# Optimization experiments

Measured on AMD Instinct MI355X. Metric: run time of the kernel, lower is better.

Reference implementation:

```python
import jax, jax.numpy as jnp
from jax import lax
import numpy as np

D_MODEL = 4096
BATCH = 2
SEQ = 8192
DEPTH = 2
DEC_BATCH = 8
DEC_SEQ = 16

CHUNK = 64
D_MIX = D_MODEL
D_A = D_MIX // 2
D_B = D_MIX - D_A
HEAD_DIM = 128
H_A = D_A // HEAD_DIM
LRU_BLOCK = 128
H_B = D_B // LRU_BLOCK
CONV_W = 4
LRU_C = 8.0
D_FF = 4 * D_MODEL
N_IN = 4 * D_A + 2 * H_A + 2 * D_B
SPLITS = (3 * D_A, 4 * D_A, 4 * D_A + H_A, 4 * D_A + 2 * H_A, 4 * D_A + 2 * H_A + D_B)
EPS = 1e-6


def _rmsnorm(x, w):
    xf = x.astype(jnp.float32)
    y = xf * lax.rsqrt(jnp.mean(xf * xf, axis=-1, keepdims=True) + EPS)
    return (y * w.astype(jnp.float32)).astype(x.dtype)


def _l2norm(x):
    xf = x.astype(jnp.float32)
    return xf * lax.rsqrt(jnp.sum(xf * xf, axis=-1, keepdims=True) + EPS)


def _causal_conv(x, prev, w):
    L = x.shape[1]
    xp = jnp.concatenate([prev.astype(x.dtype), x], axis=1)
    y = xp[:, 0:L] * w[0]
    for j in range(1, CONV_W):
        y = y + xp[:, j:j + L] * w[j]
    return y, xp[:, L:]


def _gated_delta_rule(q, k, v, g, beta, s0):
    B, L, H, K = q.shape
    V = v.shape[-1]
    pad = (-L) % CHUNK
    n = (L + pad) // CHUNK

    def blocks(t):
        t = jnp.pad(t, [(0, 0), (0, pad)] + [(0, 0)] * (t.ndim - 2))
        t = jnp.swapaxes(t, 1, 2)
        return t.reshape((B, H, n, CHUNK) + t.shape[3:])

    qc, kc, vc, gc, bc = blocks(q), blocks(k), blocks(v), blocks(g), blocks(beta)
    G = jnp.cumsum(gc, axis=-1)
    idx = jnp.arange(CHUNK)
    causal = idx[:, None] >= idx[None, :]
    strict = idx[:, None] > idx[None, :]
    diff = G[..., :, None] - G[..., None, :]
    decay = jnp.where(causal, jnp.exp(jnp.where(causal, diff, 0.0)), 0.0)
    kb = kc * bc[..., None]
    a_mat = jnp.where(strict, jnp.einsum('bhnik,bhnjk->bhnij', kb, kc) * decay, 0.0)
    rhs = jnp.concatenate([vc * bc[..., None], kb * jnp.exp(G)[..., None]], axis=-1)
    lhs = jnp.eye(CHUNK, dtype=jnp.float32) + a_mat
    sol = lax.linalg.triangular_solve(lhs, rhs, left_side=True, lower=True)
    u, w = sol[..., :V], sol[..., V:]
    qk = jnp.einsum('bhnik,bhnjk->bhnij', qc, kc) * decay
    qg = qc * jnp.exp(G)[..., None]
    kd = kc * jnp.exp(G[..., -1:] - G)[..., None]
    glast = jnp.exp(G[..., -1])

    def step(S, xs):
        u_i, w_i, qk_i, qg_i, kd_i, gl_i = xs
        v_new = u_i - jnp.einsum('bhck,bhkv->bhcv', w_i, S)
        o_i = jnp.einsum('bhck,bhkv->bhcv', qg_i, S) + jnp.einsum('bhij,bhjv->bhiv', qk_i, v_new)
        S = S * gl_i[..., None, None] + jnp.einsum('bhck,bhcv->bhkv', kd_i, v_new)
        return S, o_i

    xs = (jnp.moveaxis(u, 2, 0), jnp.moveaxis(w, 2, 0), jnp.moveaxis(qk, 2, 0),
          jnp.moveaxis(qg, 2, 0), jnp.moveaxis(kd, 2, 0), jnp.moveaxis(glast, 2, 0))
    s_final, o = lax.scan(step, s0, xs)
    o = jnp.moveaxis(o, 0, 2).reshape(B, H, n * CHUNK, V)[:, :, :L]
    return jnp.swapaxes(o, 1, 2), s_final


def _lru_scan(a, b, h0):
    b = b.at[:, 0].add(a[:, 0] * h0)

    def combine(lhs, rhs):
        a_l, b_l = lhs
        a_r, b_r = rhs
        return a_r * a_l, a_r * b_l + b_r

    _, h = lax.associative_scan(combine, (a, b), axis=1)
    return h, h[:, -1]


def _layer(x, conv_d, s_d, conv_l, h_l, p):
    B, L, _ = x.shape
    f32 = jnp.float32
    xn = _rmsnorm(x, p['w_norm_mix'])
    proj = xn @ p['w_in']
    qkv, z, b_logit, a_logit, xl, yl = jnp.split(proj, SPLITS, axis=-1)

    qkv_c, conv_d_new = _causal_conv(qkv, conv_d, p['w_conv_delta'])
    qkv_c = jax.nn.silu(qkv_c).reshape(B, L, 3, H_A, HEAD_DIM)
    q = _l2norm(qkv_c[:, :, 0]) * (HEAD_DIM ** -0.5)
    k = _l2norm(qkv_c[:, :, 1])
    v = qkv_c[:, :, 2].astype(f32)
    beta = jax.nn.sigmoid(b_logit.astype(f32))
    g = -jnp.exp(p['a_log'].astype(f32)) * jax.nn.softplus(a_logit.astype(f32) + p['dt_bias'].astype(f32))
    o, s_d_new = _gated_delta_rule(q, k, v, g, beta, s_d.astype(f32))
    o = _rmsnorm(o, p['w_norm_delta']) * jax.nn.silu(z.astype(f32).reshape(B, L, H_A, HEAD_DIM))
    delta_out = o.reshape(B, L, D_A).astype(x.dtype)

    xc, conv_l_new = _causal_conv(xl, conv_l, p['w_conv_lru'])
    xc = (xc + p['b_conv_lru']).astype(f32).reshape(B, L, H_B, LRU_BLOCK)
    gate_r = jax.nn.sigmoid(jnp.einsum('blhi,hij->blhj', xc, p['w_gate_a'].astype(f32))
                            + p['b_gate_a'].astype(f32).reshape(H_B, LRU_BLOCK))
    gate_i = jax.nn.sigmoid(jnp.einsum('blhi,hij->blhj', xc, p['w_gate_x'].astype(f32))
                            + p['b_gate_x'].astype(f32).reshape(H_B, LRU_BLOCK))
    log_a = -LRU_C * gate_r * jax.nn.softplus(-p['lam'].astype(f32).reshape(H_B, LRU_BLOCK))
    a = jnp.exp(log_a)
    b_in = jnp.sqrt(-jnp.expm1(2.0 * log_a)) * gate_i * xc
    h, h_last = _lru_scan(a.reshape(B, L, D_B), b_in.reshape(B, L, D_B), h_l.astype(f32))
    lru_out = _rmsnorm(jax.nn.gelu(yl.astype(f32)) * h, p['w_norm_lru']).astype(x.dtype)

    x = x + jnp.concatenate([delta_out, lru_out], axis=-1) @ p['w_out']
    hid = jax.nn.relu(_rmsnorm(x, p['w_norm_mlp']) @ p['w_mlp_up'])
    x = x + (hid * hid) @ p['w_mlp_down']
    return x, s_d_new, conv_d_new, h_last, conv_l_new


def _trunk(x, s_d, conv_d, h_l, conv_l, layers, w_norm_final):
    sds, cds, hls, cls = [], [], [], []
    for i in range(DEPTH):
        x, sd, cd, hl, cl = _layer(x, conv_d[i], s_d[i], conv_l[i], h_l[i], layers[i])
        sds.append(sd.astype(x.dtype))
        cds.append(cd.astype(x.dtype))
        hls.append(hl.astype(x.dtype))
        cls.append(cl.astype(x.dtype))
    y = _rmsnorm(x, w_norm_final)
    return y, jnp.stack(sds), jnp.stack(cds), jnp.stack(hls), jnp.stack(cls)


def setup_inputs(seed: int = 0) -> dict:
    key = jax.random.key(seed)
    ks = jax.random.split(key, 26)
    f32 = jnp.float32
    nrm = lambda k, shape, s: jax.random.normal(k, shape, f32) * s
    x_prompt = jax.random.normal(ks[0], (BATCH, SEQ, D_MODEL), f32)
    x_sample = jax.random.normal(ks[1], (DEC_BATCH, DEC_SEQ, D_MODEL), f32)
    state_delta = nrm(ks[2], (DEPTH, DEC_BATCH, H_A, HEAD_DIM, HEAD_DIM), 0.1)
    state_conv_delta = jax.random.normal(ks[3], (DEPTH, DEC_BATCH, CONV_W - 1, 3 * D_A), f32)
    state_lru = nrm(ks[4], (DEPTH, DEC_BATCH, D_B), 0.5)
    state_conv_lru = jax.random.normal(ks[5], (DEPTH, DEC_BATCH, CONV_W - 1, D_B), f32)
    w_norm_mix = 1.0 + nrm(ks[6], (DEPTH, D_MODEL), 0.02)
    w_in = nrm(ks[7], (DEPTH, D_MODEL, N_IN), D_MODEL ** -0.5)
    w_conv_delta = nrm(ks[8], (DEPTH, CONV_W, 3 * D_A), CONV_W ** -0.5)
    a_log = jnp.log(jax.random.uniform(ks[9], (DEPTH, H_A), f32, 1.0, 16.0))
    dt = jnp.exp(jax.random.uniform(ks[10], (DEPTH, H_A), f32, np.log(1e-3), np.log(1e-1)))
    dt_bias = dt + jnp.log(-jnp.expm1(-dt))
    w_norm_delta = 1.0 + nrm(ks[11], (DEPTH, HEAD_DIM), 0.02)
    w_conv_lru = nrm(ks[12], (DEPTH, CONV_W, D_B), CONV_W ** -0.5)
    b_conv_lru = nrm(ks[13], (DEPTH, D_B), 0.02)
    w_gate_a = nrm(ks[14], (DEPTH, H_B, LRU_BLOCK, LRU_BLOCK), LRU_BLOCK ** -0.5)
    b_gate_a = nrm(ks[15], (DEPTH, D_B), 0.02)
    w_gate_x = nrm(ks[16], (DEPTH, H_B, LRU_BLOCK, LRU_BLOCK), LRU_BLOCK ** -0.5)
    b_gate_x = nrm(ks[17], (DEPTH, D_B), 0.02)
    a_max = jax.random.uniform(ks[18], (DEPTH, D_B), f32, 0.9, 0.999)
    s = a_max ** (1.0 / LRU_C)
    lam = jnp.log(s) - jnp.log1p(-s)
    w_norm_lru = 1.0 + nrm(ks[19], (DEPTH, D_B), 0.02)
    w_out = nrm(ks[20], (DEPTH, D_MIX, D_MODEL), D_MIX ** -0.5)
    w_norm_mlp = 1.0 + nrm(ks[21], (DEPTH, D_MODEL), 0.02)
    w_mlp_up = nrm(ks[22], (DEPTH, D_MODEL, D_FF), D_MODEL ** -0.5)
    w_mlp_down = nrm(ks[23], (DEPTH, D_FF, D_MODEL), D_FF ** -0.5)
    w_norm_final = 1.0 + nrm(ks[24], (D_MODEL,), 0.02)
    return {"x_prompt": x_prompt, "x_sample": x_sample,
            "state_delta": state_delta, "state_conv_delta": state_conv_delta,
            "state_lru": state_lru, "state_conv_lru": state_conv_lru,
            "w_norm_mix": w_norm_mix, "w_in": w_in, "w_conv_delta": w_conv_delta,
            "a_log": a_log, "dt_bias": dt_bias, "w_norm_delta": w_norm_delta,
            "w_conv_lru": w_conv_lru, "b_conv_lru": b_conv_lru,
            "w_gate_a": w_gate_a, "b_gate_a": b_gate_a, "w_gate_x": w_gate_x, "b_gate_x": b_gate_x,
            "lam": lam, "w_norm_lru": w_norm_lru, "w_out": w_out,
            "w_norm_mlp": w_norm_mlp, "w_mlp_up": w_mlp_up, "w_mlp_down": w_mlp_down,
            "w_norm_final": w_norm_final}


def reference(x_prompt, x_sample, state_delta, state_conv_delta, state_lru, state_conv_lru,
              w_norm_mix, w_in, w_conv_delta, a_log, dt_bias, w_norm_delta,
              w_conv_lru, b_conv_lru, w_gate_a, b_gate_a, w_gate_x, b_gate_x,
              lam, w_norm_lru, w_out, w_norm_mlp, w_mlp_up, w_mlp_down, w_norm_final):
    layers = [dict(w_norm_mix=w_norm_mix[i], w_in=w_in[i], w_conv_delta=w_conv_delta[i],
                   a_log=a_log[i], dt_bias=dt_bias[i], w_norm_delta=w_norm_delta[i],
                   w_conv_lru=w_conv_lru[i], b_conv_lru=b_conv_lru[i],
                   w_gate_a=w_gate_a[i], b_gate_a=b_gate_a[i],
                   w_gate_x=w_gate_x[i], b_gate_x=b_gate_x[i],
                   lam=lam[i], w_norm_lru=w_norm_lru[i], w_out=w_out[i],
                   w_norm_mlp=w_norm_mlp[i], w_mlp_up=w_mlp_up[i], w_mlp_down=w_mlp_down[i])
              for i in range(DEPTH)]
    bp = x_prompt.shape[0]
    dt_x = x_prompt.dtype
    z_sd = jnp.zeros((DEPTH, bp, H_A, HEAD_DIM, HEAD_DIM), jnp.float32)
    z_cd = jnp.zeros((DEPTH, bp, CONV_W - 1, 3 * D_A), dt_x)
    z_hl = jnp.zeros((DEPTH, bp, D_B), jnp.float32)
    z_cl = jnp.zeros((DEPTH, bp, CONV_W - 1, D_B), dt_x)
    y_prompt, p_delta, p_conv_delta, p_lru, p_conv_lru = _trunk(
        x_prompt, z_sd, z_cd, z_hl, z_cl, layers, w_norm_final)
    y_sample, s_delta, s_conv_delta, s_lru, s_conv_lru = _trunk(
        x_sample, state_delta, state_conv_delta, state_lru, state_conv_lru, layers, w_norm_final)
    return (y_prompt, y_sample, p_delta, p_conv_delta, p_lru, p_conv_lru,
            s_delta, s_conv_delta, s_lru, s_conv_lru)
```

## Files before the change

### kernel.hip

```cpp
#include <hip/hip_runtime.h>
#include <cstdio>
#include <cstdint>
namespace pg8 {
#define PG8_LAS __attribute__((address_space(3)))
typedef unsigned short bf16_t;
typedef short bf16x8 __attribute__((ext_vector_type(8)));
typedef float f32x4 __attribute__((ext_vector_type(4)));
typedef unsigned u32x4 __attribute__((ext_vector_type(4)));
constexpr int BM = 256, BK = 64, HALF = 128, HTB = HALF * BK * 2  , STAGE_BYTES = 8 * HTB, NXCD = 8, WGM = 8;

__host__ __device__ __forceinline__ int lds_byte(int r, int c) { const int st = (r >> 4) * 2 + (c >> 5), rr = r & 15, cc = c & 31, ob = rr * 64 + cc * 2; return st * 1024 + (ob ^ (((ob >> 9) & 1) << 5)); }
__host__ __device__ __forceinline__ void stage_rc(int b, int& R, int& C) { const int st = b / 1024, sb = b % 1024, swz = sb ^ (((sb >> 9) & 1) << 5); R = (st >> 1) * 16 + swz / 64; C = (st & 1) * 32 + (swz % 64) / 2; }
__host__ __device__ __forceinline__ int perm32(int rho) { const int n = rho >> 4, i = rho & 15; return 8 * (i >> 2) + 4 * n + (i & 3); }

struct Unit { int pm, pn; };
struct Gemm { const bf16_t* A; const bf16_t* Bt; int M, N, K; int a_blk, b_blk; };
struct StaticOrder {
    int nM, nN, nwg, G, c;
    __host__ __device__ void init(int M, int N, int G_, int c_) { nM = M / BM; nN = N / BM; nwg = nM * nN; G = G_; c = c_; }
    __host__ __device__ bool next(int i, Unit& u) const {
        const long L = (long)i * G + c; if (L >= nwg) return false;
        int wgid = (int)L; { const int q = nwg / NXCD, r = nwg % NXCD, xcd = wgid % NXCD, off = wgid / NXCD; wgid = (xcd < r ? xcd * (q + 1) : r * (q + 1) + (xcd - r) * q) + off; }
        const int nig = WGM * nN, gid = wgid / nig, fm = gid * WGM, gsz = (nM - fm) < WGM ? (nM - fm) : WGM;
        u.pm = fm + ((wgid % nig) % gsz); u.pn = (wgid % nig) / gsz; return true;
// ... 651 lines not shown
#pragma unroll
        for (int r = 0; r < 8; ++r) { const int t = seg * 8 + r; LAS float* pa = AS + t * 132 + 2 * j2; LAS float* pb = BS + t * 132 + 2 * j2;
            const float a0 = pa[0], a1 = pa[1], b0 = pb[0], b1 = pb[1]; H0 = a0 * H0 + b0; P0 *= a0; H1 = a1 * H1 + b1; P1 *= a1; pa[0] = P0; pa[1] = P1; pb[0] = H0; pb[1] = H1; }
        SEGA[seg * 128 + 2 * j2] = P0; SEGA[seg * 128 + 2 * j2 + 1] = P1; SEGB[seg * 128 + 2 * j2] = H0; SEGB[seg * 128 + 2 * j2 + 1] = H1;
        LDS_BARRIER();
        float Pc0 = 1.f, Hc0 = 0.f, Pc1 = 1.f, Hc1 = 0.f;
        for (int s = 0; s < seg; ++s) { const float sa0 = SEGA[s * 128 + 2 * j2], sa1 = SEGA[s * 128 + 2 * j2 + 1]; Hc0 = sa0 * Hc0 + SEGB[s * 128 + 2 * j2]; Pc0 *= sa0; Hc1 = sa1 * Hc1 + SEGB[s * 128 + 2 * j2 + 1]; Pc1 *= sa1; }
        float* CHK = (float*)(a.ws + WS_CHK) + (size_t)u * 256;
#pragma unroll
        for (int r = 0; r < 8; ++r) { const int t = seg * 8 + r; if (t < L) { const float pa0 = AS[t * 132 + 2 * j2], pa1 = AS[t * 132 + 2 * j2 + 1], hb0 = BS[t * 132 + 2 * j2], hb1 = BS[t * 132 + 2 * j2 + 1];
                const float h0 = hb0 + pa0 * Hc0, h1 = hb1 + pa1 * Hc1, c0 = Pc0 * pa0, c1 = Pc1 * pa1; const size_t o = (size_t)(rowbase + t) * DB + g * 128 + 2 * j2;
                __builtin_nontemporal_store(pk2(h0, h1), (GAS unsigned*)(HLOC + o)); __builtin_nontemporal_store(pk2(c0, c1), (GAS unsigned*)(CUM + o));
                if (t == L - 1) { *(GAS f32x2_t*)(CHK + 2 * j2) = (f32x2_t){c0, c1}; *(GAS f32x2_t*)(CHK + 128 + 2 * j2) = (f32x2_t){h0, h1}; } } }
    }
    LDS_BARRIER();
}

DI void delta_sample_task(const Args& a, int l, int ts, int lane) {
    const int fr = lane & 15, fq = lane >> 4, b = ts >> 7, h = (ts >> 3) & 15, vs = ts & 7, u = NUNIT_P + b * NH + h;
    const unsigned char* rec = a.ws + WS_DF + (size_t)u * DF_STRIDE;
    const float* s0 = a.in[2] + ((size_t)(l * NBS + b) * NH + h) * 128 * 128;
    f32x4 S[8];
#pragma unroll
    for (int m = 0; m < 8; ++m)
#pragma unroll
        for (int r = 0; r < 4; ++r) S[m][r] = *(const GAS float*)(s0 + (size_t)(16 * m + 4 * fq + r) * 128 + 16 * vs + fr);
    bf16x8 Sb[4];
#pragma unroll
    for (int s = 0; s < 4; ++s) { Sb[s] = pack8(S[2 * s], S[2 * s + 1]); *(GAS bf16x8*)(a.ws + WS_SST + (size_t)u * 32768 + (size_t)((vs * 4 + s) * 64 + lane) * 16) = Sb[s]; }
    const float gl = *(const GAS float*)(rec + DF_GL);
    float* so = a.out + O_SD + ((size_t)(l * NBS + b) * NH + h) * 128 * 128;
#pragma unroll
    for (int m = 0; m < 8; ++m) { f32x4 acc = S[m] * gl + bf4_to_f32(*(const GAS v2u*)(rec + DF_BN + (size_t)((vs * 8 + m) * 64 + lane) * 8));
#pragma unroll
        for (int s = 0; s < 4; ++s) acc = MFMA16(*(const GAS bf16x8*)(rec + DF_MP + (size_t)((m * 4 + s) * 64 + lane) * 16), Sb[s], acc);
#pragma unroll
        for (int r = 0; r < 4; ++r) *(GAS float*)(so + (size_t)(16 * m + 4 * fq + r) * 128 + 16 * vs + fr) = acc[r]; }
}
DI void seq_phase(const Args& a, int l, int c, LAS unsigned char* lds, int wave, int lane) {
    const float* CHK = (const float*)(a.ws + WS_CHK); float* HIN = (float*)(a.ws + WS_HIN);
    if (c >= 128) { const int cc = c - 128;
        delta_sample_task(a, l, cc * 8 + wave, lane);
        if (wave < 2) { const int idx = (cc * 2 + wave) * 64 + lane, b = idx >> 11, ch = idx & 2047; const float* ck = CHK + (size_t)(NUNIT_P + b * NH + (ch >> 7)) * 256 + (ch & 127);
            *(GAS float*)(a.out + O_SL + (size_t)(l * NBS + b) * DB + ch) = *(const GAS float*)(ck) * a.in[4][(size_t)(l * NBS + b) * DB + ch] + *(const GAS float*)(ck + 128); }
        convert_range2(a, l, I_IN + I_G + cc * NWAVES + wave, CV_SPLIT, 128 * NWAVES, (LAS float*)(lds + wave * 16384), lane);
        return; }
    const int jj = c >> 3, bh = (c & 7) * 4 + (jj >> 2), vs = (jj & 3) * 2 + (wave & 1), b = bh >> 4, h = bh & 15, fr = lane & 15, fq = lane >> 4;
    const int u0 = (b << 11) + h;
    const unsigned char* rec0 = a.ws + WS_DF + (size_t)u0 * DF_STRIDE; constexpr size_t USTEP = 16 * DF_STRIDE;
    const int lw = wave - 2;
    unsigned soff[8], doff[8];
#pragma unroll
    for (int k = 0; k < 8; ++k) { const int p = lw * 8 + k; soff[k] = (unsigned)(p < 32 ? DF_MP + p * 1024 : DF_BN + (jj & 3) * 8192 + (p - 32) * 1024) + lane * 16; doff[k] = (unsigned)(p * 1024 + lane * 16); }
    const int lidx = (c & 63) * 64 + lane, lb = lidx >> 11, lch = lidx & 2047;
    const bool lru_on = (wave == 7) && (c < 64);
    float* hin_w = HIN + (c < 64 ? (size_t)0 : (size_t)NBP * NCH * DB);
    f32x4 S[8]; float H = 0.f;
#pragma unroll
    for (int m = 0; m < 8; ++m) S[m] = (f32x4){0.f, 0.f, 0.f, 0.f};
#define SQ_BAR() do { asm volatile("s_waitcnt lgkmcnt(0)" ::: "memory"); __builtin_amdgcn_s_barrier(); asm volatile("" ::: "memory"); } while (0)
    if (wave < 2) {
        SQ_BAR();
        for (int n = 0; n < NCH; ++n) { LAS unsigned char* sb = lds + L_SQ + (n & 1) * SQ_SLOT;
            bf16x8 Sb[4];
#pragma unroll
            for (int s = 0; s < 4; ++s) { Sb[s] = pack8(S[2 * s], S[2 * s + 1]); __builtin_nontemporal_store(Sb[s], (GAS bf16x8*)(a.ws + WS_SST + (size_t)(u0 + 16 * n) * 32768 + (size_t)((vs * 4 + s) * 64 + lane) * 16)); }
            bf16x8 mp[8][4]; v2u bn[8];
#pragma unroll
            for (int m = 0; m < 8; ++m) {
#pragma unroll
                for (int s = 0; s < 4; ++s) mp[m][s] = *(const LAS bf16x8*)(sb + ((m * 4 + s) * 64 + lane) * 16);
                bn[m] = *(const LAS v2u*)(sb + 32768 + wave * 4096 + (m * 64 + lane) * 8); }
            const float gl = *(const LAS float*)(sb + 40960);
            __builtin_amdgcn_sched_barrier(0);
#pragma unroll
            for (int m = 0; m < 8; ++m) S[m] = S[m] * gl + bf4_to_f32(bn[m]);
#pragma unroll
            for (int s = 0; s < 4; ++s)
#pragma unroll
                for (int m = 0; m < 8; ++m) S[m] = MFMA16(mp[m][s], Sb[s], S[m]);
            __builtin_amdgcn_sched_barrier(0);
            SQ_BAR(); }
    } else if (wave <= 6) {
        v4u buf[4][8]; float glb[4];
#define SQ_ISSUE(q, n) do { const int n_ = (n) < NCH ? (n) : NCH - 1; const unsigned char* r_ = rec0 + (size_t)n_ * USTEP; \
        _Pragma("unroll") for (int k = 0; k < 8; ++k) buf[q][k] = *(const GAS v4u*)(r_ + soff[k]); glb[q] = *(const GAS float*)(r_ + DF_GL); } while (0)
#define SQ_WRITE(q, slot) do { _Pragma("unroll") for (int k = 0; k < 8; ++k) *(LAS v4u*)(lds + L_SQ + (slot) * SQ_SLOT + doff[k]) = buf[q][k]; \
        *(LAS float*)(lds + L_SQ + (slot) * SQ_SLOT + 40960 + 4 * (4 - lw)) = glb[q]; } while (0)
        SQ_ISSUE(0, 0); SQ_ISSUE(1, 1); SQ_ISSUE(2, 2); SQ_ISSUE(3, 3);
        SQ_WRITE(0, 0);
        SQ_BAR();
        for (int t = 0; t < NCH; t += 4) {
#pragma unroll
            for (int q = 0; q < 4; ++q) {
                SQ_ISSUE(q, t + q + 4);
                SQ_WRITE((q + 1) & 3, (q + 1) & 1);
                SQ_BAR(); } }
#undef SQ_ISSUE
#undef SQ_WRITE
    } else {
        float la[4], lbv[4];
#define LR_ISSUE(q, n) do { const int n_ = (n) < NCH ? (n) : NCH - 1; const float* ck_ = CHK + (size_t)((lb << 11) + (n_ << 4) + (lch >> 7)) * 256 + (lch & 127); la[q] = *(const GAS float*)(ck_); lbv[q] = *(const GAS float*)(ck_ + 128); } while (0)
        LR_ISSUE(0, 0); LR_ISSUE(1, 1); LR_ISSUE(2, 2); LR_ISSUE(3, 3);
        SQ_BAR();
        for (int t = 0; t < NCH; t += 4) {
#pragma unroll
            for (int q = 0; q < 4; ++q) {
                *(GAS float*)(hin_w + (size_t)(lb * NCH + t + q) * DB + lch) = H; H = la[q] * H + lbv[q]; LR_ISSUE(q, t + q + 4);
                SQ_BAR(); } }
#undef LR_ISSUE
    }
#undef SQ_BAR
    if (wave < 2) { float* so = a.out + O_PD + ((size_t)(l * NBP + b) * NH + h) * 128 * 128;
#pragma unroll
        for (int m = 0; m < 8; ++m)
#pragma unroll
            for (int r = 0; r < 4; ++r) *(GAS float*)(so + (size_t)(16 * m + 4 * fq + r) * 128 + 16 * vs + fr) = S[m][r]; }
    else if (lru_on) *(GAS float*)(a.out + O_PL + (size_t)(l * NBP + lb) * DB + lch) = H;
}
struct PostRaw { bf16x8 sb[4]; bf16x8 qe[16]; v2u ou[4]; v4u z[2]; };
DI void delta_post_issue(const Args& a, int u, int tid, PostRaw& r) {
    asm volatile("" : "+v"(tid)); const int lane = tid & 63, wave = __builtin_amdgcn_readfirstlane(tid >> 6);
    bool samp; int b, n, h, rowbase, L; unit_decode(u, samp, b, n, h, rowbase, L);
    const unsigned char* rec = a.ws + WS_DF + (size_t)u * DF_STRIDE; const unsigned char* sst = a.ws + WS_SST + (size_t)u * 32768 + (size_t)wave * 4096;
#pragma unroll
    for (int s = 0; s < 4; ++s) r.sb[s] = *(const GAS bf16x8*)(sst + (size_t)(s * 64 + lane) * 16);
#pragma unroll
    for (int i = 0; i < 16; ++i) r.qe[i] = *(const GAS bf16x8*)(rec + DF_QE + (size_t)(i * 64 + lane) * 16);
#pragma unroll
    for (int mi = 0; mi < 4; ++mi) r.ou[mi] = *(const GAS v2u*)(rec + DF_OU + (size_t)((wave * 4 + mi) * 64 + lane) * 8);
    const int row = tid >> 3, seg = tid & 7; const size_t grow = (size_t)(rowbase + (row < L ? row : 0));
#pragma unroll
    for (int k2 = 0; k2 < 2; ++k2) r.z[k2] = *(const GAS v4u*)((const bf16*)(a.ws + WS_PROJ) + grow * NINP + C_Z + h * 128 + 16 * seg + 8 * k2);
}
DI void delta_post_unit(const Args& a, int l, int u, int u_next, LAS unsigned char* lds, int tid, PostRaw& raw, const f32x4 (&wnd)[4]) {
    const int tid_in = tid; asm volatile("" : "+v"(tid)); const int lane = tid & 63, wave = __builtin_amdgcn_readfirstlane(tid >> 6), fr = lane & 15, fq = lane >> 4;
    bool samp; int b, n, h, rowbase, L; unit_decode(u, samp, b, n, h, rowbase, L);
    LAS float* OL = (LAS float*)(lds + L_OL);
#pragma unroll
    for (int mi = 0; mi < 4; ++mi) { f32x4 acc = bf4_to_f32(raw.ou[mi]);
#pragma unroll
        for (int s = 0; s < 4; ++s) acc = MFMA16(raw.qe[mi * 4 + s], raw.sb[s], acc);
#pragma unroll
        for (int r = 0; r < 4; ++r) OL[(16 * mi + 4 * fq + r) * 132 + 16 * wave + fr] = acc[r]; }
    const v4u z0 = raw.z[0], z1 = raw.z[1];
    delta_post_issue(a, u_next, tid_in, raw);
    LDS_BARRIER();
    {   const int row = tid >> 3, seg = tid & 7; f32x4 o[4]; float ss = 0.f;
#pragma unroll
        for (int k = 0; k < 4; ++k) { o[k] = *(const LAS f32x4*)(OL + row * 132 + 16 * seg + 4 * k); ss += (o[k].x * o[k].x + o[k].y * o[k].y) + (o[k].z * o[k].z + o[k].w * o[k].w); }
        ss += __shfl_xor(ss, 1); ss += __shfl_xor(ss, 2); ss += __shfl_xor(ss, 4);
        const float rs = rsqrtf(ss * (1.f / 128.f) + EPS);
        if (row < L) { const size_t grow = (size_t)(rowbase + row);
#pragma unroll
            for (int k2 = 0; k2 < 2; ++k2) { const v4u zz = k2 ? z1 : z0;
                const f32x4 w0 = wnd[2 * k2], w1 = wnd[2 * k2 + 1]; const f32x4 a0 = o[2 * k2], a1 = o[2 * k2 + 1];
                v4u r; r.x = pk2(a0.x * rs * w0.x * silu_(bflo(zz.x)), a0.y * rs * w0.y * silu_(bfhi(zz.x))); r.y = pk2(a0.z * rs * w0.z * silu_(bflo(zz.y)), a0.w * rs * w0.w * silu_(bfhi(zz.y)));
                r.z = pk2(a1.x * rs * w1.x * silu_(bflo(zz.z)), a1.y * rs * w1.y * silu_(bfhi(zz.z))); r.w = pk2(a1.z * rs * w1.z * silu_(bflo(zz.w)), a1.w * rs * w1.w * silu_(bfhi(zz.w)));
                *(GAS v4u*)((bf16*)(a.ws + WS_MIX) + grow * D + h * 128 + 16 * seg + 8 * k2) = r; } }
    }
    LDS_BARRIER();
}
struct LruRowRaw { v4u yy[4], hl[4], cm[4]; f32x4 hi[8]; };
DI void post_row_load(const Args& a, int l, int row, int lane, LruRowRaw& r) {
    const bf16* PROJ = (const bf16*)(a.ws + WS_PROJ); const bf16* HLOC = (const bf16*)(a.ws + WS_HLOC); const bf16* CUM = (const bf16*)(a.ws + WS_CUM);
    const float* hin = row < MP ? (const float*)(a.ws + WS_HIN) + (size_t)((row >> 13) * NCH + ((row & (SEQ - 1)) >> 6)) * DB : a.in[4] + (size_t)(l * NBS + ((row - MP) >> 4)) * DB;
    const int c0 = 32 * lane;
#pragma unroll
    for (int k2 = 0; k2 < 4; ++k2) { r.yy[k2] = *(const GAS v4u*)(PROJ + (size_t)row * NINP + C_YL + c0 + 8 * k2); const size_t o = (size_t)row * DB + c0 + 8 * k2;
        r.hl[k2] = *(const GAS v4u*)(HLOC + o); r.cm[k2] = *(const GAS v4u*)(CUM + o); r.hi[2 * k2] = *(const GAS f32x4*)(hin + c0 + 8 * k2); r.hi[2 * k2 + 1] = *(const GAS f32x4*)(hin + c0 + 8 * k2 + 4); }
}
DI void post_row_finish(const Args& a, int row, int lane, const LruRowRaw& r, const f32x4 (&wn)[8]) {
    bf16* MIX = (bf16*)(a.ws + WS_MIX); const int c0 = 32 * lane;
    float y[32]; float ss = 0.f;
#pragma unroll
    for (int k2 = 0; k2 < 4; ++k2) { const v4u yy = r.yy[k2], hl8 = r.hl[k2], cm8 = r.cm[k2];
        const float gy[8] = {bflo(yy.x), bfhi(yy.x), bflo(yy.y), bfhi(yy.y), bflo(yy.z), bfhi(yy.z), bflo(yy.w), bfhi(yy.w)};
        const float hl[8] = {bflo(hl8.x), bfhi(hl8.x), bflo(hl8.y), bfhi(hl8.y), bflo(hl8.z), bfhi(hl8.z), bflo(hl8.w), bfhi(hl8.w)};
        const float cm[8] = {bflo(cm8.x), bfhi(cm8.x), bflo(cm8.y), bfhi(cm8.y), bflo(cm8.z), bfhi(cm8.z), bflo(cm8.w), bfhi(cm8.w)};
#pragma unroll
        for (int hh = 0; hh < 2; ++hh) { const f32x4 hi = r.hi[2 * k2 + hh];
#pragma unroll
            for (int e = 0; e < 4; ++e) { const float hv = hl[4 * hh + e] + cm[4 * hh + e] * hi[e]; const float v = gelu_tanh_(gy[4 * hh + e]) * hv; y[8 * k2 + 4 * hh + e] = v; ss += v * v; } } }
    const float rs = rsqrtf(wave_sum(ss) * (1.f / DB) + EPS);
#pragma unroll
    for (int k2 = 0; k2 < 4; ++k2) { const f32x4 w0 = wn[2 * k2], w1 = wn[2 * k2 + 1];
        v4u o; o.x = pk2(y[8 * k2] * rs * w0.x, y[8 * k2 + 1] * rs * w0.y); o.y = pk2(y[8 * k2 + 2] * rs * w0.z, y[8 * k2 + 3] * rs * w0.w);
        o.z = pk2(y[8 * k2 + 4] * rs * w1.x, y[8 * k2 + 5] * rs * w1.y); o.w = pk2(y[8 * k2 + 6] * rs * w1.z, y[8 * k2 + 7] * rs * w1.w);
        *(GAS v4u*)(MIX + (size_t)row * D + DA + c0 + 8 * k2) = o; }
}
DI void post_phase(const Args& a, int l, int gw, int NGW, int lane) {
    bf16* MIX = (bf16*)(a.ws + WS_MIX); const bf16* PROJ = (const bf16*)(a.ws + WS_PROJ);
    f32x4 wn[8];
#pragma unroll
    for (int k = 0; k < 8; ++k) wn[k] = *(const GAS f32x4*)(a.in[19] + (size_t)l * DB + 32 * lane + 4 * k);
    {
        LruRowRaw ra; int m = gw; if (m < MR) post_row_load(a, l, m, lane, ra);
        for (; m < MR; m += NGW) { const int mn = m + NGW < MR ? m + NGW : m; LruRowRaw rb; post_row_load(a, l, mn, lane, rb); post_row_finish(a, m, lane, ra, wn); ra = rb; } }
    for (int m = MR + gw; m < MPAD; m += NGW) { GAS v4u* o = (GAS v4u*)(MIX + (size_t)m * D) + lane;
#pragma unroll
        for (int j = 0; j < 8; ++j) o[64 * j] = (v4u){0u, 0u, 0u, 0u}; }
    const int gt = gw * 64 + lane, NT = NGW * 64;
    for (int i = gt; i < (NBP + NBS) * 3 * 8192; i += NT) { const int col = i & 8191, rr = (i >> 13) % 3, st = i / (3 * 8192);
        const int row = st < NBP ? st * SEQ + SEQ - 3 + rr : MP + (st - NBP) * LS + LS - 3 + rr;
        const float v = bf2f(*(const GAS bf16*)(PROJ + (size_t)row * NINP + (col < QKV ? col : C_XL + col - QKV)));
        if (col < QKV) { float* d = st < NBP ? a.out + O_PCD + ((size_t)(l * NBP + st) * 3 + rr) * QKV : a.out + O_SCD + ((size_t)(l * NBS + st - NBP) * 3 + rr) * QKV; *(GAS float*)(d + col) = v; }
        else { float* d = st < NBP ? a.out + O_PCL + ((size_t)(l * NBP + st) * 3 + rr) * DB : a.out + O_SCL + ((size_t)(l * NBS + st - NBP) * 3 + rr) * DB; *(GAS float*)(d + col - QKV) = v; } }
}
DI void final_norm_phase(const Args& a, int gw, int NGW, int lane) {
    const GAS f32x4* wr = (const GAS f32x4*)a.in[24] + lane;
    for (int mb = gw; mb < MR; mb += 2 * NGW) { f32x4 v[2][16];
#pragma unroll
        for (int r = 0; r < 2; ++r) { const int m = mb + r * NGW < MR ? mb + r * NGW : mb; const GAS f32x4* xr = (const GAS f32x4*)(a.out + (size_t)m * D) + lane;
#pragma unroll
            for (int j = 0; j < 16; ++j) v[r][j] = xr[64 * j]; }
#pragma unroll
        for (int r = 0; r < 2; ++r) { const int m = mb + r * NGW; float s = 0.f;
#pragma unroll
            for (int j = 0; j < 16; ++j) s += (v[r][j].x * v[r][j].x + v[r][j].y * v[r][j].y) + (v[r][j].z * v[r][j].z + v[r][j].w * v[r][j].w);
            const float rstd = rsqrtf(wave_sum(s) * (1.f / D) + EPS);
            if (m < MR) { GAS f32x4* xo = (GAS f32x4*)(a.out + (size_t)m * D) + lane;
#pragma unroll
                for (int j = 0; j < 16; ++j) xo[64 * j] = v[r][j] * rstd * wr[64 * j]; } } }
}
constexpr int TG_A = 0, TG_B = 34816, TG_BUF = 52224;
static_assert(2 * TG_BUF <= LDSCTL_OFF && 4 * 8704 * 4 <= LDSCTL_OFF, "thin GEMM LDS");
template <class F> DI void thin_gemm_unit(const bf16* A, int lda, int a_blk, int arow0, const bf16* Bt, int ldb, int b_blk, int brow0, int kslab, LAS unsigned char* lds, int tid, F&& epi) {
    asm volatile("" : "+v"(tid)); const int lane = tid & 63, wave = __builtin_amdgcn_readfirstlane(tid >> 6), fr = lane & 15, fq = lane >> 4, wm = wave >> 2, ks = wave & 3;
    const int nchunk = kslab >> 7, koff = (int)(blockIdx.x >> 3) & (nchunk - 1);
    const bf16* ga[4]; const bf16* gb[2]; unsigned da[4], db[2];
#pragma unroll
    for (int i = 0; i < 4; ++i) { const int row = 16 * wave + 4 * i + fq; ga[i] = a_blk ? A + (size_t)(fr >> 3) * 16384 + (size_t)(arow0 + row) * 64 + 8 * (fr & 7) : A + (size_t)row * lda + 8 * fr; da[i] = (unsigned)(TG_A + row * 272 + 16 * fr); }
#pragma unroll
    for (int i = 0; i < 2; ++i) { const int row = 8 * wave + 4 * i + fq; gb[i] = b_blk ? Bt + (size_t)(fr >> 3) * 16384 + (size_t)(brow0 + row) * 64 + 8 * (fr & 7) : Bt + (size_t)row * ldb + 8 * fr; db[i] = (unsigned)(TG_B + row * 272 + 16 * fr); }
    const size_t astep = a_blk ? 32768 : 128, bstep = b_blk ? 32768 : 128;
    v4u buf[4][6];
#define TG_ISSUE(q, ch) do { const int c_ = (((ch) < nchunk ? (ch) : nchunk - 1) + koff) & (nchunk - 1); \
        _Pragma("unroll") for (int i = 0; i < 4; ++i) buf[q][i] = *(const GAS v4u*)(ga[i] + c_ * astep); _Pragma("unroll") for (int i = 0; i < 2; ++i) buf[q][4 + i] = *(const GAS v4u*)(gb[i] + c_ * bstep); } while (0)
#define TG_WRITE(q, b) do { _Pragma("unroll") for (int i = 0; i < 4; ++i) *(LAS v4u*)(lds + (b) * TG_BUF + da[i]) = buf[q][i]; _Pragma("unroll") for (int i = 0; i < 2; ++i) *(LAS v4u*)(lds + (b) * TG_BUF + db[i]) = buf[q][4 + i]; } while (0)
    f32x4 acc[4][4];
#pragma unroll
    for (int mi = 0; mi < 4; ++mi)
#pragma unroll
        for (int ni = 0; ni < 4; ++ni) acc[mi][ni] = (f32x4){0.f, 0.f, 0.f, 0.f};
#define TG_FENCE() asm volatile("" ::: "memory")
#define TG_SYNC() do { asm volatile("s_waitcnt lgkmcnt(0)" ::: "memory"); __builtin_amdgcn_s_barrier(); asm volatile("" ::: "memory"); } while (0)
    TG_ISSUE(0, 0); TG_FENCE(); TG_ISSUE(1, 1); TG_FENCE(); TG_ISSUE(2, 2); TG_FENCE(); TG_ISSUE(3, 3); TG_FENCE();
    TG_WRITE(0, 0); TG_FENCE(); TG_ISSUE(0, 4); TG_FENCE(); TG_SYNC();
    for (int t = 0; t < nchunk; t += 4) {
#pragma unroll
        for (int q = 0; q < 4; ++q) {
            TG_WRITE((q + 1) & 3, (q + 1) & 1);
            TG_FENCE(); TG_ISSUE((q + 1) & 3, t + q + 5); TG_FENCE();
            const LAS unsigned char* sb = lds + (q & 1) * TG_BUF;
            bf16x8 af[4], bfr[4];
#pragma unroll
            for (int mi = 0; mi < 4; ++mi) af[mi] = *(const LAS bf16x8*)(sb + TG_A + (64 * wm + 16 * mi + fr) * 272 + 16 * fq + 64 * ks);
#pragma unroll
            for (int ni = 0; ni < 4; ++ni) bfr[ni] = *(const LAS bf16x8*)(sb + TG_B + (16 * ni + fr) * 272 + 16 * fq + 64 * ks);
#pragma unroll
            for (int mi = 0; mi < 4; ++mi)
#pragma unroll
                for (int ni = 0; ni < 4; ++ni) acc[mi][ni] = MFMA16(af[mi], bfr[ni], acc[mi][ni]);
            TG_SYNC();
        }
    }
#undef TG_ISSUE
#undef TG_FENCE
#undef TG_WRITE
#undef TG_SYNC
    asm volatile("s_waitcnt vmcnt(0) lgkmcnt(0)" ::: "memory"); __builtin_amdgcn_s_barrier(); asm volatile("" ::: "memory");
    LAS float* R = (LAS float*)lds;
#pragma unroll
    for (int mi = 0; mi < 4; ++mi)
#pragma unroll
        for (int ni = 0; ni < 4; ++ni)
#pragma unroll
            for (int r = 0; r < 4; ++r) R[ks * 8704 + (64 * wm + 16 * mi + 4 * fq + r) * 68 + 16 * ni + fr] = acc[mi][ni][r];
    __syncthreads();
    { const int row = tid >> 2, col0 = (tid & 3) * 16; f32x4 v[4];
#pragma unroll
      for (int k = 0; k < 4; ++k) { const LAS float* rp = R + row * 68 + col0 + 4 * k; v[k] = (*(const LAS f32x4*)(rp) + *(const LAS f32x4*)(rp + 8704)) + (*(const LAS f32x4*)(rp + 2 * 8704) + *(const LAS f32x4*)(rp + 3 * 8704)); }
      epi(row, col0, v); }
    __syncthreads();
}
constexpr int N_PHASES = 19;
__global__ void __launch_bounds__(NTHR, 2) fwd(Args a) {
    extern __shared__ __attribute__((aligned(16))) unsigned char lds_raw[];
    LAS unsigned char* lds = (LAS unsigned char*)lds_raw;
    const int tid0 = threadIdx.x;
    const int G = gridDim.x, c = blockIdx.x, NGW = G * NWAVES;
#define FRESH() int tid = tid0; asm volatile("" : "+v"(tid)); const int lane = tid & 63, wave = __builtin_amdgcn_readfirstlane(tid >> 6), gw = c * NWAVES + wave; (void)lane; (void)gw
    const int lo = a.ph_lo, hi = a.ph_hi;
    for (int u = tid0; u < (LDS_BYTES - LDSCTL_OFF) / 4; u += NTHR) ((LAS unsigned*)(lds + LDSCTL_OFF))[u] = 0u;
    __syncthreads();
    const bool use_bar = (hi - lo) > 1;
    XcdBarrier bar; bar.bar = (unsigned*)(a.ws + WS_CTL) + CW_BAR; bar.x = 0; bar.st = nullptr;
    if (use_bar) bar = xcd_barrier_post((unsigned*)(a.ws + WS_CTL) + CW_BAR, (volatile LAS unsigned*)(lds + MISC_OFF) + 8);
#define IN(k) (lo <= (k) && (k) < hi)
#define SEAM(k) do { if (IN(k) && IN((k) + 1)) xcd_barrier(bar); } while (0)
    float* X = a.out;
    float* RSA = (float*)(a.ws + WS_RSA); float* RSB = (float*)(a.ws + WS_RSB);
    bf16* XN = (bf16*)(a.ws + WS_XN); bf16* PROJ = (bf16*)(a.ws + WS_PROJ); bf16* MIX = (bf16*)(a.ws + WS_MIX); bf16* HID = (bf16*)(a.ws + WS_HID);
    bf16* WIN = (bf16*)(a.ws + WS_WIN); bf16* WOUT = (bf16*)(a.ws + WS_WOUT); bf16* WUP = (bf16*)(a.ws + WS_WUP); bf16* WDN = (bf16*)(a.ws + WS_WDN);
    { constexpr int l = 0; constexpr int ph = 9 * l;
        if (IN(ph + 0)) { FRESH(); p0_weights(a, l, lds, gw, NGW, wave, lane);
            norm_phase(a.in[0], a.in[1], X, l == 0, a.in[6] + (size_t)l * D, XN, gw, NGW, lane); }
        SEAM(ph + 0);
        if (IN(ph + 1)) { FRESH(); pg8::Gemm g{XN, WIN, MPAD, NINP, D, 0, 1}; pg8::StaticOrder S; S.init(MPAD, NINP, G, c); pg8::EpiBf16<0> E{PROJ, NINP, 0, 0};
            pg8::gemm_phase<pg8::EpiBf16<0>, pg8::StaticOrder, true, true>(lds, g, S, E, tid);
            if (c >= 113) { LAS float* scr = (LAS float*)(lds + wave * 16384);
                convert_range(a, l, CV_SPLIT + (c - 113) * NWAVES + wave, CV_ITEMS, (G - 113) * NWAVES, scr, lane); } }
        SEAM(ph + 1);
        if (IN(ph + 2)) {
            { v2u xraw[19]; unsigned sraw = 0u; DInv inv; delta_inv_load(a, l, c & 15, tid0, inv); delta_issue(a, c, tid0, xraw, sraw);
              for (int u = c; u < NUNIT; u += G) delta_prepass_unit(a, l, u, u + G < NUNIT ? u + G : u, lds, tid0, xraw, sraw, inv); }
            { v2u xraw[7]; LInv inv; lru_inv_load(a, l, (G - 1 - c) & 15, tid0, inv); lru_issue(a, G - 1 - c, tid0, xraw);
              for (int u = (G - 1 - c); u < NUNIT; u += G) lru_prepass_unit(a, l, u, u + G < NUNIT ? u + G : u, lds, tid0, xraw, inv); }
        }
        SEAM(ph + 2);
        if (IN(ph + 3)) { FRESH(); seq_phase(a, l, c, lds, wave, lane); }
        SEAM(ph + 3);
        if (IN(ph + 4)) { { PostRaw raw; f32x4 wnd[4]; for (int q = 0; q < 4; ++q) wnd[q] = *(const GAS f32x4*)(a.in[11] + (size_t)l * 128 + 16 * (tid0 & 7) + 4 * q);
            delta_post_issue(a, c, tid0, raw); for (int u = c; u < NUNIT; u += G) delta_post_unit(a, l, u, u + G < NUNIT ? u + G : u, lds, tid0, raw, wnd); } FRESH(); post_phase(a, l, gw, NGW, lane); }
        SEAM(ph + 4);
        if (IN(ph + 5)) { FRESH(); pg8::Gemm g{MIX, WOUT, MP, D, D, 0, 1}; pg8::StaticOrder S; S.init(MP, D, G, c); pg8::EpiResid<true> E{l == 0 ? a.in[0] : X, X, D, XN, nullptr, 0.f, 0.f};
            pg8::gemm_phase<pg8::EpiResid<true>, pg8::StaticOrder, true, true>(lds, g, S, E, tid);
            if (l == 0 && c >= 64) { LAS float* scr = (LAS float*)(lds + wave * 16384);
                convert_range(a, 1, (c - 64) * NWAVES + wave, I_IN + I_G, 192 * NWAVES, scr, lane); }
            if (c < 64) { const int j = c;
                thin_gemm_unit(MIX + (size_t)MP * D, D, 0, 0, WOUT + (size_t)(j >> 2) * (D / 64) * 16384, 0, 1, (j & 3) * 64, D, lds, tid0, [&](int row, int col0, const f32x4 (&v)[4]) {
                    GAS f32x4* d = (GAS f32x4*)(X + (size_t)(MP + row) * D + 64 * j + col0); const GAS f32x4* bs = l == 0 ? (const GAS f32x4*)(a.in[1] + (size_t)row * D + 64 * j + col0) : (const GAS f32x4*)d;
                    f32x4 x[4];
                    for (int q = 0; q < 4; ++q) { x[q] = bs[q] + v[q]; d[q] = x[q]; }
                    v4u o0, o1; o0.x = pk2(x[0].x, x[0].y); o0.y = pk2(x[0].z, x[0].w); o0.z = pk2(x[1].x, x[1].y); o0.w = pk2(x[1].z, x[1].w); o1.x = pk2(x[2].x, x[2].y); o1.y = pk2(x[2].z, x[2].w); o1.z = pk2(x[3].x, x[3].y); o1.w = pk2(x[3].z, x[3].w);
                    GAS v4u* xb = (GAS v4u*)(XN + (size_t)(MP + row) * D + 64 * j + col0); xb[0] = o0; xb[1] = o1; }); } }
        SEAM(ph + 5);
        if (IN(ph + 7)) { FRESH(); rowss_phase(XN, RSB, 0, MR, gw, NGW, lane);
            pg8::Gemm g{XN, WUP, MP, DFF, D, 0, 1}; pg8::StaticOrder S; S.init(MP, DFF, G, c); pg8::EpiBf16<1> E{HID, DFF, DFF / 64, 1};
            pg8::gemm_phase<pg8::EpiBf16<1>, pg8::StaticOrder, true, true>(lds, g, S, E, tid);
            for (int j = c; j < DFF / 64; j += G)
                thin_gemm_unit(XN + (size_t)MP * D, D, 0, 0, WUP + (size_t)(j >> 2) * (D / 64) * 16384, 0, 1, (j & 3) * 64, D, lds, tid0, [&](int row, int col0, const f32x4 (&v)[4]) {
                    float r[16];
                    for (int q = 0; q < 4; ++q) for (int e = 0; e < 4; ++e) { const float t = fmaxf(v[q][e], 0.f); r[4 * q + e] = t * t; }
                    v4u o0, o1; o0.x = pk2(r[0], r[1]); o0.y = pk2(r[2], r[3]); o0.z = pk2(r[4], r[5]); o0.w = pk2(r[6], r[7]); o1.x = pk2(r[8], r[9]); o1.y = pk2(r[10], r[11]); o1.z = pk2(r[12], r[13]); o1.w = pk2(r[14], r[15]);
                    GAS v4u* d = (GAS v4u*)(HID + ((size_t)(MP / 256) * (DFF / 64) + j) * 16384 + (size_t)row * 64 + col0); d[0] = o0; d[1] = o1; }); }
        SEAM(ph + 7);
        if (IN(ph + 8)) { FRESH(); pg8::Gemm g{HID, WDN, MP, D, DFF, 1, 1};     pg8::DownOrder S; S.init(c);
            { pg8::EpiResid<false> E{X, X, D, nullptr, RSB, 1.f / D, EPS}; pg8::gemm_phase<pg8::EpiResid<false>, pg8::DownOrder, true, true>(lds, g, S, E, tid); }
            for (int uu = c; uu < 256; uu += G) { const int j = uu >> 2, ks = uu & 3;
                thin_gemm_unit(HID + ((size_t)(MP / 256) * (DFF / 64) + ks * 64) * 16384, 0, 1, 0, WDN + ((size_t)(j >> 2) * (DFF / 64) + ks * 64) * 16384, 0, 1, (j & 3) * 64, 4096, lds, tid0, [&](int row, int col0, const f32x4 (&v)[4]) {
                    float* d = X + (size_t)(MP + row) * D + 64 * j + col0; const float sc = __builtin_amdgcn_rcpf(*(const GAS float*)(RSB + MP + row) * (1.f / D) + EPS);
                    for (int q = 0; q < 4; ++q) for (int e = 0; e < 4; ++e) (void)__hip_atomic_fetch_add(d + 4 * q + e, v[q][e] * sc, __ATOMIC_RELAXED, __HIP_MEMORY_SCOPE_AGENT); }); } }
        SEAM(ph + 8);
    }
    { constexpr int l = 1; constexpr int ph = 9 * l;
        if (IN(ph + 0)) { FRESH(); p0_weights(a, l, lds, gw, NGW, wave, lane);
            norm_phase(a.in[0], a.in[1], X, l == 0, a.in[6] + (size_t)l * D, XN, gw, NGW, lane); }
        SEAM(ph + 0);
        if (IN(ph + 1)) { FRESH(); pg8::Gemm g{XN, WIN, MPAD, NINP, D, 0, 1}; pg8::StaticOrder S; S.init(MPAD, NINP, G, c); pg8::EpiBf16<0> E{PROJ, NINP, 0, 0};
            pg8::gemm_phase<pg8::EpiBf16<0>, pg8::StaticOrder, true, true>(lds, g, S, E, tid);
            if (c >= 113) { LAS float* scr = (LAS float*)(lds + wave * 16384);
                convert_range(a, l, CV_SPLIT + (c - 113) * NWAVES + wave, CV_ITEMS, (G - 113) * NWAVES, scr, lane); } }
        SEAM(ph + 1);
        if (IN(ph + 2)) {
            { v2u xraw[19]; unsigned sraw = 0u; DInv inv; delta_inv_load(a, l, c & 15, tid0, inv); delta_issue(a, c, tid0, xraw, sraw);
              for (int u = c; u < NUNIT; u += G) delta_prepass_unit(a, l, u, u + G < NUNIT ? u + G : u, lds, tid0, xraw, sraw, inv); }
            { v2u xraw[7]; LInv inv; lru_inv_load(a, l, (G - 1 - c) & 15, tid0, inv); lru_issue(a, G - 1 - c, tid0, xraw);
              for (int u = (G - 1 - c); u < NUNIT; u += G) lru_prepass_unit(a, l, u, u + G < NUNIT ? u + G : u, lds, tid0, xraw, inv); }
        }
        SEAM(ph + 2);
        if (IN(ph + 3)) { FRESH(); seq_phase(a, l, c, lds, wave, lane); }
        SEAM(ph + 3);
        if (IN(ph + 4)) { { PostRaw raw; f32x4 wnd[4]; for (int q = 0; q < 4; ++q) wnd[q] = *(const GAS f32x4*)(a.in[11] + (size_t)l * 128 + 16 * (tid0 & 7) + 4 * q);
            delta_post_issue(a, c, tid0, raw); for (int u = c; u < NUNIT; u += G) delta_post_unit(a, l, u, u + G < NUNIT ? u + G : u, lds, tid0, raw, wnd); } FRESH(); post_phase(a, l, gw, NGW, lane); }
        SEAM(ph + 4);
        if (IN(ph + 5)) { FRESH(); pg8::Gemm g{MIX, WOUT, MP, D, D, 0, 1}; pg8::StaticOrder S; S.init(MP, D, G, c); pg8::EpiResid<true> E{l == 0 ? a.in[0] : X, X, D, XN, nullptr, 0.f, 0.f};
            pg8::gemm_phase<pg8::EpiResid<true>, pg8::StaticOrder, true, true>(lds, g, S, E, tid);
            if (c < 64) { const int j = c;
                thin_gemm_unit(MIX + (size_t)MP * D, D, 0, 0, WOUT + (size_t)(j >> 2) * (D / 64) * 16384, 0, 1, (j & 3) * 64, D, lds, tid0, [&](int row, int col0, const f32x4 (&v)[4]) {
                    GAS f32x4* d = (GAS f32x4*)(X + (size_t)(MP + row) * D + 64 * j + col0); const GAS f32x4* bs = l == 0 ? (const GAS f32x4*)(a.in[1] + (size_t)row * D + 64 * j + col0) : (const GAS f32x4*)d;
                    f32x4 x[4];
                    for (int q = 0; q < 4; ++q) { x[q] = bs[q] + v[q]; d[q] = x[q]; }
                    v4u o0, o1; o0.x = pk2(x[0].x, x[0].y); o0.y = pk2(x[0].z, x[0].w); o0.z = pk2(x[1].x, x[1].y); o0.w = pk2(x[1].z, x[1].w); o1.x = pk2(x[2].x, x[2].y); o1.y = pk2(x[2].z, x[2].w); o1.z = pk2(x[3].x, x[3].y); o1.w = pk2(x[3].z, x[3].w);
                    GAS v4u* xb = (GAS v4u*)(XN + (size_t)(MP + row) * D + 64 * j + col0); xb[0] = o0; xb[1] = o1; }); } }
        SEAM(ph + 5);
        if (IN(ph + 7)) { FRESH(); rowss_phase(XN, RSB, 0, MR, gw, NGW, lane);
            pg8::Gemm g{XN, WUP, MP, DFF, D, 0, 1}; pg8::StaticOrder S; S.init(MP, DFF, G, c); pg8::EpiBf16<1> E{HID, DFF, DFF / 64, 1};
            pg8::gemm_phase<pg8::EpiBf16<1>, pg8::StaticOrder, true, true>(lds, g, S, E, tid);
            for (int j = c; j < DFF / 64; j += G)
                thin_gemm_unit(XN + (size_t)MP * D, D, 0, 0, WUP + (size_t)(j >> 2) * (D / 64) * 16384, 0, 1, (j & 3) * 64, D, lds, tid0, [&](int row, int col0, const f32x4 (&v)[4]) {
                    float r[16];
                    for (int q = 0; q < 4; ++q) for (int e = 0; e < 4; ++e) { const float t = fmaxf(v[q][e], 0.f); r[4 * q + e] = t * t; }
                    v4u o0, o1; o0.x = pk2(r[0], r[1]); o0.y = pk2(r[2], r[3]); o0.z = pk2(r[4], r[5]); o0.w = pk2(r[6], r[7]); o1.x = pk2(r[8], r[9]); o1.y = pk2(r[10], r[11]); o1.z = pk2(r[12], r[13]); o1.w = pk2(r[14], r[15]);
                    GAS v4u* d = (GAS v4u*)(HID + ((size_t)(MP / 256) * (DFF / 64) + j) * 16384 + (size_t)row * 64 + col0); d[0] = o0; d[1] = o1; }); }
        SEAM(ph + 7);
        if (IN(ph + 8)) { FRESH(); pg8::Gemm g{HID, WDN, MP, D, DFF, 1, 1};     pg8::DownOrder S; S.init(c);
            { pg8::EpiResid<false> E{X, X, D, nullptr, RSB, 1.f / D, EPS}; pg8::gemm_phase<pg8::EpiResid<false>, pg8::DownOrder, true, true>(lds, g, S, E, tid); }
            for (int uu = c; uu < 256; uu += G) { const int j = uu >> 2, ks = uu & 3;
                thin_gemm_unit(HID + ((size_t)(MP / 256) * (DFF / 64) + ks * 64) * 16384, 0, 1, 0, WDN + ((size_t)(j >> 2) * (DFF / 64) + ks * 64) * 16384, 0, 1, (j & 3) * 64, 4096, lds, tid0, [&](int row, int col0, const f32x4 (&v)[4]) {
                    float* d = X + (size_t)(MP + row) * D + 64 * j + col0; const float sc = __builtin_amdgcn_rcpf(*(const GAS float*)(RSB + MP + row) * (1.f / D) + EPS);
                    for (int q = 0; q < 4; ++q) for (int e = 0; e < 4; ++e) (void)__hip_atomic_fetch_add(d + 4 * q + e, v[q][e] * sc, __ATOMIC_RELAXED, __HIP_MEMORY_SCOPE_AGENT); }); } }
        SEAM(ph + 8);
    }
    if (IN(18)) { FRESH(); final_norm_phase(a, gw, NGW, lane); }
#undef IN
#undef SEAM
}

#ifndef PROBE_PH
#define PROBE_PH -1
#endif
#ifndef MK_SPLIT
#define MK_SPLIT 0
#endif
extern "C" void kernel_launch(void* const* d_in, const int* in_sizes, int n_in, void* d_out, int out_size, void* d_ws, size_t ws_size, hipStream_t stream) {
    static int grid = 0;
    if (grid == 0) {
        if (n_in != 25 || (size_t)out_size != O_END || ws_size < WS_END) { fprintf(stderr, "kernel_launch: unexpected sizes n_in %d out %d ws %zu (need %zu)\n", n_in, out_size, ws_size, (size_t)WS_END); grid = -1; return; }
        int dev = 0, cus = 0, per_cu = 0;
        if (hipGetDevice(&dev) != hipSuccess || hipDeviceGetAttribute(&cus, hipDeviceAttributeMultiprocessorCount, dev) != hipSuccess) { grid = -1; return; }
        if (hipFuncSetAttribute((const void*)fwd, hipFuncAttributeMaxDynamicSharedMemorySize, LDS_BYTES) != hipSuccess) { fprintf(stderr, "kernel_launch: hipFuncSetAttribute failed\n"); grid = -1; return; }
        if (hipOccupancyMaxActiveBlocksPerMultiprocessor(&per_cu, (const void*)fwd, NTHR, LDS_BYTES) != hipSuccess || per_cu < 1) fprintf(stderr, "kernel_launch: occupancy query reports %d\n", per_cu);
        (void)hipGetLastError();
        if (cus != 256) { fprintf(stderr, "kernel_launch: built for a 256-CU device (one workgroup per CU), found %d\n", cus); grid = -1; return; }
        grid = cus;
    }
    if (grid < 0) return;
    if (hipMemsetAsync((char*)d_ws + WS_CTL, 0, CTL_ZERO_BYTES, stream) != hipSuccess) return;
    Args a{};
    for (int i = 0; i < 25; ++i) a.in[i] = (const float*)d_in[i];
    a.out = (float*)d_out; a.ws = (unsigned char*)d_ws;
#if MK_SPLIT
    for (int k = 0; k < N_PHASES; ++k) { a.ph_lo = k; a.ph_hi = k + 1; hipLaunchKernelGGL(fwd, dim3(grid), dim3(NTHR), LDS_BYTES, stream, a);
        if (k < 18 && (k % 9) == PROBE_PH) hipLaunchKernelGGL(fwd, dim3(grid), dim3(NTHR), LDS_BYTES, stream, a); }
#else
    a.ph_lo = 0; a.ph_hi = N_PHASES; hipLaunchKernelGGL(fwd, dim3(grid), dim3(NTHR), LDS_BYTES, stream, a);
#endif
}
```

Before: 12.37 ms.

## Replace atomic split-K accumulation in decode down-proj with partial buffers plus reduction

The decode-batch MLP down projection used to accumulate four K-split partials into X with per-element float atomics. It now writes each split's partials to a scratch buffer that reuses the projection workspace. After a grid barrier, one wave per row sums the four partials, scales by the RMS factor and adds the result into X. The thin W_out units are also spread out to every fourth workgroup, with the weight conversion work interleaved on the remaining ones. This trades atomic contention for an extra grid barrier, scratch traffic, and reuse of a workspace that must be free at that point.

```diff
diff --git a/kernel.hip b/kernel.hip
--- a/kernel.hip
+++ b/kernel.hip
@@ -977,6 +977,7 @@
     float* X = a.out;
     float* RSA = (float*)(a.ws + WS_RSA); float* RSB = (float*)(a.ws + WS_RSB);
     bf16* XN = (bf16*)(a.ws + WS_XN); bf16* PROJ = (bf16*)(a.ws + WS_PROJ); bf16* MIX = (bf16*)(a.ws + WS_MIX); bf16* HID = (bf16*)(a.ws + WS_HID);
+    float* PART = (float*)(a.ws + WS_PROJ);
     bf16* WIN = (bf16*)(a.ws + WS_WIN); bf16* WOUT = (bf16*)(a.ws + WS_WOUT); bf16* WUP = (bf16*)(a.ws + WS_WUP); bf16* WDN = (bf16*)(a.ws + WS_WDN);
     { constexpr int l = 0; constexpr int ph = 9 * l;
         if (IN(ph + 0)) { FRESH(); p0_weights(a, l, lds, gw, NGW, wave, lane);
@@ -1001,9 +1002,9 @@
         SEAM(ph + 4);
         if (IN(ph + 5)) { FRESH(); pg8::Gemm g{MIX, WOUT, MP, D, D, 0, 1}; pg8::StaticOrder S; S.init(MP, D, G, c); pg8::EpiResid<true> E{l == 0 ? a.in[0] : X, X, D, XN, nullptr, 0.f, 0.f};
             pg8::gemm_phase<pg8::EpiResid<true>, pg8::StaticOrder, true, true>(lds, g, S, E, tid);
-            if (l == 0 && c >= 64) { LAS float* scr = (LAS float*)(lds + wave * 16384);
-                convert_range(a, 1, (c - 64) * NWAVES + wave, I_IN + I_G, 192 * NWAVES, scr, lane); }
-            if (c < 64) { const int j = c;
+            if (l == 0 && (c & 3) != 0) { LAS float* scr = (LAS float*)(lds + wave * 16384);
+                convert_range(a, 1, ((c >> 2) * 3 + (c & 3) - 1) * NWAVES + wave, I_IN + I_G, 192 * NWAVES, scr, lane); }
+            if ((c & 3) == 0) { const int j = c >> 2;
                 thin_gemm_unit(MIX + (size_t)MP * D, D, 0, 0, WOUT + (size_t)(j >> 2) * (D / 64) * 16384, 0, 1, (j & 3) * 64, D, lds, tid0, [&](int row, int col0, const f32x4 (&v)[4]) {
                     GAS f32x4* d = (GAS f32x4*)(X + (size_t)(MP + row) * D + 64 * j + col0); const GAS f32x4* bs = l == 0 ? (const GAS f32x4*)(a.in[1] + (size_t)row * D + 64 * j + col0) : (const GAS f32x4*)d;
                     f32x4 x[4];
@@ -1025,8 +1026,18 @@
             { pg8::EpiResid<false> E{X, X, D, nullptr, RSB, 1.f / D, EPS}; pg8::gemm_phase<pg8::EpiResid<false>, pg8::DownOrder, true, true>(lds, g, S, E, tid); }
             for (int uu = c; uu < 256; uu += G) { const int j = uu >> 2, ks = uu & 3;
                 thin_gemm_unit(HID + ((size_t)(MP / 256) * (DFF / 64) + ks * 64) * 16384, 0, 1, 0, WDN + ((size_t)(j >> 2) * (DFF / 64) + ks * 64) * 16384, 0, 1, (j & 3) * 64, 4096, lds, tid0, [&](int row, int col0, const f32x4 (&v)[4]) {
-                    float* d = X + (size_t)(MP + row) * D + 64 * j + col0; const float sc = __builtin_amdgcn_rcpf(*(const GAS float*)(RSB + MP + row) * (1.f / D) + EPS);
-                    for (int q = 0; q < 4; ++q) for (int e = 0; e < 4; ++e) (void)__hip_atomic_fetch_add(d + 4 * q + e, v[q][e] * sc, __ATOMIC_RELAXED, __HIP_MEMORY_SCOPE_AGENT); }); } }
+                    GAS f32x4* d = (GAS f32x4*)(PART + ((size_t)ks * MS + row) * D + 64 * j + col0);
+                    for (int q = 0; q < 4; ++q) d[q] = v[q]; }); }
+            if (use_bar) xcd_barrier(bar);
+            if (gw < MS) { const int row = gw; const float sc = __builtin_amdgcn_rcpf(*(const GAS float*)(RSB + MP + row) * (1.f / D) + EPS);
+                GAS f32x4* xr = (GAS f32x4*)(X + (size_t)(MP + row) * D) + lane;
+                for (int jb = 0; jb < 16; jb += 4) { f32x4 x[4], pp[4][4];
+#pragma unroll
+                    for (int jj = 0; jj < 4; ++jj) { x[jj] = xr[64 * (jb + jj)];
+#pragma unroll
+                        for (int k4 = 0; k4 < 4; ++k4) pp[k4][jj] = ((const GAS f32x4*)(PART + ((size_t)k4 * MS + row) * D) + lane)[64 * (jb + jj)]; }
+#pragma unroll
+                    for (int jj = 0; jj < 4; ++jj) xr[64 * (jb + jj)] = x[jj] + ((pp[0][jj] + pp[1][jj]) + (pp[2][jj] + pp[3][jj])) * sc; } } }
         SEAM(ph + 8);
     }
     { constexpr int l = 1; constexpr int ph = 9 * l;
@@ -1052,7 +1063,7 @@
         SEAM(ph + 4);
         if (IN(ph + 5)) { FRESH(); pg8::Gemm g{MIX, WOUT, MP, D, D, 0, 1}; pg8::StaticOrder S; S.init(MP, D, G, c); pg8::EpiResid<true> E{l == 0 ? a.in[0] : X, X, D, XN, nullptr, 0.f, 0.f};
             pg8::gemm_phase<pg8::EpiResid<true>, pg8::StaticOrder, true, true>(lds, g, S, E, tid);
-            if (c < 64) { const int j = c;
+            if ((c & 3) == 0) { const int j = c >> 2;
                 thin_gemm_unit(MIX + (size_t)MP * D, D, 0, 0, WOUT + (size_t)(j >> 2) * (D / 64) * 16384, 0, 1, (j & 3) * 64, D, lds, tid0, [&](int row, int col0, const f32x4 (&v)[4]) {
                     GAS f32x4* d = (GAS f32x4*)(X + (size_t)(MP + row) * D + 64 * j + col0); const GAS f32x4* bs = l == 0 ? (const GAS f32x4*)(a.in[1] + (size_t)row * D + 64 * j + col0) : (const GAS f32x4*)d;
                     f32x4 x[4];
@@ -1074,8 +1085,18 @@
             { pg8::EpiResid<false> E{X, X, D, nullptr, RSB, 1.f / D, EPS}; pg8::gemm_phase<pg8::EpiResid<false>, pg8::DownOrder, true, true>(lds, g, S, E, tid); }
             for (int uu = c; uu < 256; uu += G) { const int j = uu >> 2, ks = uu & 3;
                 thin_gemm_unit(HID + ((size_t)(MP / 256) * (DFF / 64) + ks * 64) * 16384, 0, 1, 0, WDN + ((size_t)(j >> 2) * (DFF / 64) + ks * 64) * 16384, 0, 1, (j & 3) * 64, 4096, lds, tid0, [&](int row, int col0, const f32x4 (&v)[4]) {
-                    float* d = X + (size_t)(MP + row) * D + 64 * j + col0; const float sc = __builtin_amdgcn_rcpf(*(const GAS float*)(RSB + MP + row) * (1.f / D) + EPS);
-                    for (int q = 0; q < 4; ++q) for (int e = 0; e < 4; ++e) (void)__hip_atomic_fetch_add(d + 4 * q + e, v[q][e] * sc, __ATOMIC_RELAXED, __HIP_MEMORY_SCOPE_AGENT); }); } }
+                    GAS f32x4* d = (GAS f32x4*)(PART + ((size_t)ks * MS + row) * D + 64 * j + col0);
+                    for (int q = 0; q < 4; ++q) d[q] = v[q]; }); }
+            if (use_bar) xcd_barrier(bar);
+            if (gw < MS) { const int row = gw; const float sc = __builtin_amdgcn_rcpf(*(const GAS float*)(RSB + MP + row) * (1.f / D) + EPS);
+                GAS f32x4* xr = (GAS f32x4*)(X + (size_t)(MP + row) * D) + lane;
+                for (int jb = 0; jb < 16; jb += 4) { f32x4 x[4], pp[4][4];
+#pragma unroll
+                    for (int jj = 0; jj < 4; ++jj) { x[jj] = xr[64 * (jb + jj)];
+#pragma unroll
+                        for (int k4 = 0; k4 < 4; ++k4) pp[k4][jj] = ((const GAS f32x4*)(PART + ((size_t)k4 * MS + row) * D) + lane)[64 * (jb + jj)]; }
+#pragma unroll
+                    for (int jj = 0; jj < 4; ++jj) xr[64 * (jb + jj)] = x[jj] + ((pp[0][jj] + pp[1][jj]) + (pp[2][jj] + pp[3][jj])) * sc; } } }
         SEAM(ph + 8);
     }
     if (IN(18)) { FRESH(); final_norm_phase(a, gw, NGW, lane); }
```

Result: no change. 12.26 ms (-0.9%).
